# Optimization experiments

Hardware: AMD Instinct MI355X
Metric: run time of the kernel (lower is better)

Reference implementation:

```python
"""Hybrid decoder layer with parallel head groups (Hymba-style integration).

Per layer (pre-RMSNorm, plain residual adds):
  1. mixing sub-layer: one combined input projection D_MODEL -> 4096 columns,
     partitioned into [diff-attn Q | diff-attn K | diff-attn V | pooling input].
     Head group A: causal differential attention (4 heads, NoPE).
     Head group B: causal multi-scale pooling mixer (4 channel groups, windows 2/4/8/16).
     Outputs concatenated over head groups -> one output projection.
  2. cross-attention sub-layer: 4 heads into 256 memory tokens.
  3. dense SwiGLU channel mixer.
Final RMSNorm.

Inputs:  x (BATCH, SEQ, D_MODEL) float32, mem (BATCH, 256, D_MODEL) float32, weights.
Output:  (BATCH, SEQ, D_MODEL).
"""
import math
import jax, jax.numpy as jnp
from jax import lax

D_MODEL = 2048
BATCH = 2
SEQ = 16384
DEPTH = 1

MEM_LEN = 256
D_ATTN = D_MODEL // 2
D_POOL = D_MODEL - D_ATTN
DIFF_HEAD_DIM = 128
N_DIFF_HEADS = D_ATTN // (2 * DIFF_HEAD_DIM)
D_IN = 3 * D_ATTN + D_POOL
POOL_WINDOWS = (2, 4, 8, 16)
N_POOL_GROUPS = len(POOL_WINDOWS)
POOL_GROUP_DIM = D_POOL // N_POOL_GROUPS
N_XATTN_HEADS = 4
XATTN_HEAD_DIM = D_MODEL // N_XATTN_HEADS
D_FF = -(-8 * D_MODEL // (3 * 256)) * 256
Q_BLOCK = 128
EPS = 1e-6
NEG_INF = -1e30


def _lambda_init(layer_idx):
    return 0.8 - 0.6 * math.exp(-0.3 * layer_idx)


def _rmsnorm(x, g):
    x32 = x.astype(jnp.float32)
    y = x32 * lax.rsqrt(jnp.mean(x32 * x32, axis=-1, keepdims=True) + EPS)
    return (y * g.astype(jnp.float32)).astype(x.dtype)


def _diff_attention(q, k, v, lam):
    """Causal differential attention, swept over 128-query blocks.
    q, k: (B, S, H, 2, d)  two query/key halves per head; v: (B, S, H, 2d); lam: scalar.
    Returns (B, S, H, 2d)."""
    B, S, H, _, d = q.shape
    nb = S // Q_BLOCK
    qh = q.transpose(0, 2, 3, 1, 4)
    kh = k.transpose(0, 2, 3, 1, 4)
    vh = v.transpose(0, 2, 1, 3)
    qb = qh.reshape(B, H, 2, nb, Q_BLOCK, d).transpose(3, 0, 1, 2, 4, 5)
    kpos = jnp.arange(S)
    scale = d ** -0.5

    def block(args):
        i, qi = args
        qpos = i * Q_BLOCK + jnp.arange(Q_BLOCK)
        s = jnp.einsum('bhmqd,bhmkd->bhmqk', qi, kh).astype(jnp.float32) * scale
        s = jnp.where(kpos[None, :] <= qpos[:, None], s, NEG_INF)
        p = jax.nn.softmax(s, axis=-1)
        wgt = p[:, :, 0] - lam * p[:, :, 1]
        return jnp.einsum('bhqk,bhkd->bhqd', wgt.astype(vh.dtype), vh)

    o = lax.map(block, (jnp.arange(nb), qb))
    return o.transpose(1, 0, 3, 2, 4).reshape(B, S, H, 2 * d)


def _multiscale_pool(u, w, scale):
    """Causal multi-scale pooling: channel group g takes the trailing mean over
    POOL_WINDOWS[g] positions (cumulative-sum form, fewer positions at the start)
    minus the token itself, then a per-group linear map and per-channel scale.
    u: (B, S, D_POOL); w: (G, Cg, Cg); scale: (D_POOL,)."""
    B, S, C = u.shape
    u32 = u.astype(jnp.float32)
    cs = jnp.concatenate([jnp.zeros((B, 1, C), jnp.float32), jnp.cumsum(u32, axis=1)], axis=1)
    csg = cs.reshape(B, S + 1, N_POOL_GROUPS, POOL_GROUP_DIM)
    ug = u32.reshape(B, S, N_POOL_GROUPS, POOL_GROUP_DIM)
    t = jnp.arange(S)
    outs = []
    for g, wl in enumerate(POOL_WINDOWS):
        upper = csg[:, 1:, g]
        lower = jnp.concatenate([jnp.zeros((B, wl - 1, POOL_GROUP_DIM), jnp.float32),
                                 csg[:, :S - wl + 1, g]], axis=1)
        cnt = jnp.minimum(t + 1, wl).astype(jnp.float32)[None, :, None]
        outs.append((upper - lower) / cnt - ug[:, :, g])
    pooled = jnp.stack(outs, axis=2).astype(u.dtype)
    mixed = jnp.einsum('bsgc,gcd->bsgd', pooled, w)
    return mixed.reshape(B, S, C) * scale


def _cross_attention(h, m, wq, wkv, wo):
    """Multi-head cross-attention from sequence h (B,S,D) into memory m (B,M,D)."""
    B, S, _ = h.shape
    M = m.shape[1]
    q = (h @ wq).reshape(B, S, N_XATTN_HEADS, XATTN_HEAD_DIM)
    kv = (m @ wkv).reshape(B, M, 2, N_XATTN_HEADS, XATTN_HEAD_DIM)
    k, v = kv[:, :, 0], kv[:, :, 1]
    s = jnp.einsum('bshd,bmhd->bhsm', q, k).astype(jnp.float32) * (XATTN_HEAD_DIM ** -0.5)
    p = jax.nn.softmax(s, axis=-1).astype(v.dtype)
    o = jnp.einsum('bhsm,bmhd->bshd', p, v).reshape(B, S, D_MODEL)
    return o @ wo


def _swiglu(h, w_gate, w_up, w_down):
    return (jax.nn.silu(h @ w_gate) * (h @ w_up)) @ w_down


def setup_inputs(seed: int = 0) -> dict:
    key = jax.random.key(seed)
    ks = jax.random.split(key, 24)

    def nrm(k, shape, s):
        return jax.random.normal(k, shape, jnp.float32) * s

    def gain(k, shape):
        return 1.0 + 0.02 * jax.random.normal(k, shape, jnp.float32)

    return {
        "x": nrm(ks[0], (BATCH, SEQ, D_MODEL), 1.0),
        "mem": nrm(ks[1], (BATCH, MEM_LEN, D_MODEL), 1.0),
        "norm_mix": gain(ks[2], (DEPTH, D_MODEL)),
        "w_in": nrm(ks[3], (DEPTH, D_MODEL, D_IN), D_MODEL ** -0.5),
        "lambda_q1": nrm(ks[4], (DEPTH, DIFF_HEAD_DIM), 0.1),
        "lambda_k1": nrm(ks[5], (DEPTH, DIFF_HEAD_DIM), 0.1),
        "lambda_q2": nrm(ks[6], (DEPTH, DIFF_HEAD_DIM), 0.1),
        "lambda_k2": nrm(ks[7], (DEPTH, DIFF_HEAD_DIM), 0.1),
        "subln": gain(ks[8], (DEPTH, 2 * DIFF_HEAD_DIM)),
        "pool_w": nrm(ks[9], (DEPTH, N_POOL_GROUPS, POOL_GROUP_DIM, POOL_GROUP_DIM), POOL_GROUP_DIM ** -0.5),
        "pool_scale": gain(ks[10], (DEPTH, D_POOL)),
        "w_o": nrm(ks[11], (DEPTH, D_MODEL, D_MODEL), D_MODEL ** -0.5),
        "norm_xattn": gain(ks[12], (DEPTH, D_MODEL)),
        "norm_mem": gain(ks[13], (DEPTH, D_MODEL)),
        "wq_x": nrm(ks[14], (DEPTH, D_MODEL, D_MODEL), D_MODEL ** -0.5),
        "wkv_x": nrm(ks[15], (DEPTH, D_MODEL, 2 * D_MODEL), D_MODEL ** -0.5),
        "wo_x": nrm(ks[16], (DEPTH, D_MODEL, D_MODEL), D_MODEL ** -0.5),
        "norm_ffn": gain(ks[17], (DEPTH, D_MODEL)),
        "w_gate": nrm(ks[18], (DEPTH, D_MODEL, D_FF), D_MODEL ** -0.5),
        "w_up": nrm(ks[19], (DEPTH, D_MODEL, D_FF), D_MODEL ** -0.5),
        "w_down": nrm(ks[20], (DEPTH, D_FF, D_MODEL), D_FF ** -0.5),
        "norm_final": gain(ks[21], (D_MODEL,)),
    }


def reference(x, mem, norm_mix, w_in, lambda_q1, lambda_k1, lambda_q2, lambda_k2,
              subln, pool_w, pool_scale, w_o, norm_xattn, norm_mem, wq_x, wkv_x,
              wo_x, norm_ffn, w_gate, w_up, w_down, norm_final):
    B, S, _ = x.shape
    for l in range(DEPTH):
        lam_init = _lambda_init(l)
        h = _rmsnorm(x, norm_mix[l])
        proj = h @ w_in[l]
        q = proj[..., :D_ATTN].reshape(B, S, N_DIFF_HEADS, 2, DIFF_HEAD_DIM)
        k = proj[..., D_ATTN:2 * D_ATTN].reshape(B, S, N_DIFF_HEADS, 2, DIFF_HEAD_DIM)
        v = proj[..., 2 * D_ATTN:3 * D_ATTN].reshape(B, S, N_DIFF_HEADS, 2 * DIFF_HEAD_DIM)
        u = proj[..., 3 * D_ATTN:]
        lam = (jnp.exp(jnp.sum(lambda_q1[l].astype(jnp.float32) * lambda_k1[l].astype(jnp.float32)))
               - jnp.exp(jnp.sum(lambda_q2[l].astype(jnp.float32) * lambda_k2[l].astype(jnp.float32)))
               + lam_init)
        o_attn = _diff_attention(q, k, v, lam)
        o_attn = (_rmsnorm(o_attn, subln[l]) * (1.0 - lam_init)).reshape(B, S, D_ATTN)
        o_pool = _multiscale_pool(u, pool_w[l], pool_scale[l])
        x = x + jnp.concatenate([o_attn, o_pool], axis=-1) @ w_o[l]
        hx = _rmsnorm(x, norm_xattn[l])
        m = _rmsnorm(mem, norm_mem[l])
        x = x + _cross_attention(hx, m, wq_x[l], wkv_x[l], wo_x[l])
        hf = _rmsnorm(x, norm_ffn[l])
        x = x + _swiglu(hf, w_gate[l], w_up[l], w_down[l])
    return _rmsnorm(x, norm_final)
```

## Files before the change

kernel.hip:

```cpp
#include <hip/hip_runtime.h>
#include <hip/hip_bf16.h>
#include <hip/hip_cooperative_groups.h>
#include <cstdio>
#include <cstdint>
namespace cg = cooperative_groups;

#ifndef PROBE_DUP
#define PROBE_DUP -1
#endif
#ifndef PROBE_SEAMS
#define PROBE_SEAMS 0
#endif
#ifndef MK_PER_PHASE
#define MK_PER_PHASE 0
#endif

constexpr int BATCH = 2, SEQ = 16384, DM = 2048, MEM = 256, DIN = 4096, DFF = 5632;
constexpr int M = BATCH * SEQ;
constexpr float EPS = 1e-6f;
constexpr float LAM_INIT = 0.2f;

namespace pg8 {
#define PG8_LAS __attribute__((address_space(3)))
typedef unsigned short bf16_t;
// ... 7 lines not shown
__host__ __device__ __forceinline__ int perm32(int rho) { const int n = rho >> 4, i = rho & 15; return 8 * (i >> 2) + 4 * n + (i & 3); }

struct Unit { int pm, pn, z; };
struct Gemm { const bf16_t* A; const bf16_t* Bt; int lda, ldb, K, ZH; long sAb, sAh, sBb, sBh; };

struct StaticOrder {
    int nM, nN, nwg, G, c;
    __device__ void init(int Mr, int N, int G_, int c_) { nM = Mr / BM; nN = N / BM; nwg = nM * nN; G = G_; c = c_; }
    __device__ bool next(int i, Unit& u) const {
        const long L = (long)i * G + c; if (L >= nwg) return false;
        int wgid = (int)L; { const int q = nwg / NXCD, r = nwg % NXCD, xcd = wgid % NXCD, off = wgid / NXCD; wgid = (xcd < r ? xcd * (q + 1) : r * (q + 1) + (xcd - r) * q) + off; }
        const int nig = WGM * nN, gid = wgid / nig, fm = gid * WGM, gsz = (nM - fm) < WGM ? (nM - fm) : WGM;
        u.pm = fm + ((wgid % nig) % gsz); u.pn = (wgid % nig) / gsz; u.z = 0; return true;
    }
};
struct BatchOrder {
    int nM, nN, nwg, G, c;
    __device__ void init(int Mr, int N, int Z, int G_, int c_) { nM = Mr / BM; nN = N / BM; nwg = nM * nN * Z; G = G_; c = c_; }
    __device__ bool next(int i, Unit& u) const {
        const long L = (long)i * G + c; if (L >= nwg) return false;
        int l = (int)L; u.pn = l % nN; l /= nN; u.pm = l % nM; u.z = l / nM; return true;
    }
};

__device__ __forceinline__ unsigned cvt_pk_bf16(float lo, float hi) { unsigned r; asm volatile("v_cvt_pk_bf16_f32 %0, %1, %2" : "=v"(r) : "v"(lo), "v"(hi)); return r; }

typedef f32x4 Acc[2][2][4][2];

struct EpiBf16 {
    static constexpr bool PERM = true;
// ... 88 lines not shown
#pragma unroll
            for (int m = 0; m < 4; ++m) { bf16_t* rowp = O + (size_t)(row0 + ai * HALF + m * 16) * ldc + col0;
                float h[8];
#pragma unroll
                for (int n = 0; n < 2; ++n)
#pragma unroll
                    for (int e = 0; e < 4; ++e) { const float gt = acc[ai][0][m][n][e], up = acc[ai][1][m][n][e];
                        const float sg = __builtin_amdgcn_rcpf(1.f + __builtin_amdgcn_exp2f(-1.4426950408889634f * gt));
                        h[n * 4 + e] = gt * sg * up; }
                u32x4 w; w.x = cvt_pk_bf16(h[0], h[1]); w.y = cvt_pk_bf16(h[2], h[3]); w.z = cvt_pk_bf16(h[4], h[5]); w.w = cvt_pk_bf16(h[6], h[7]);
                *(u32x4*)rowp = w; }
    }
};
struct EpiSoftmax {
    static constexpr bool PERM = true;
    bf16_t* O; long sOz; float sc2;
    __device__ __forceinline__ void operator()(Acc& acc, const Unit& u, int wr, int wc, int fr, int fq, PG8_LAS unsigned char* xl) const {
        PG8_LAS float* MX = (PG8_LAS float*)xl;
        PG8_LAS float* SMv = (PG8_LAS float*)(xl + 4096);
#pragma unroll
        for (int ai = 0; ai < 2; ++ai)
#pragma unroll
            for (int m = 0; m < 4; ++m) { float mx = -3.0e38f;
#pragma unroll
                for (int bj = 0; bj < 2; ++bj)
#pragma unroll
                    for (int n = 0; n < 2; ++n) { f32x4 s = acc[ai][bj][m][n] * sc2; acc[ai][bj][m][n] = s; mx = fmaxf(mx, fmaxf(fmaxf(s[0], s[1]), fmaxf(s[2], s[3]))); }
                mx = fmaxf(mx, __shfl_xor(mx, 16)); mx = fmaxf(mx, __shfl_xor(mx, 32));
                if (fq == 0) MX[(ai * HALF + wr * 64 + m * 16 + fr) * 4 + wc] = mx; }
        asm volatile("s_waitcnt lgkmcnt(0)" ::: "memory"); __builtin_amdgcn_s_barrier(); asm volatile("" ::: "memory");
#pragma unroll
// ... 7 lines not shown
#pragma unroll
                    for (int n = 0; n < 2; ++n) { f32x4 s = acc[ai][bj][m][n];
#pragma unroll
                        for (int e = 0; e < 4; ++e) { s[e] = __builtin_amdgcn_exp2f(s[e] - rm); sm += s[e]; }
                        acc[ai][bj][m][n] = s; }
                sm += __shfl_xor(sm, 16); sm += __shfl_xor(sm, 32);
                if (fq == 0) SMv[r * 4 + wc] = sm; }
        asm volatile("s_waitcnt lgkmcnt(0)" ::: "memory"); __builtin_amdgcn_s_barrier(); asm volatile("" ::: "memory");
        const int row0 = u.pm * BM + wr * 64 + fr, col0 = wc * 32 + 8 * fq;
        bf16_t* base = O + (size_t)u.z * sOz;
#pragma unroll
        for (int ai = 0; ai < 2; ++ai)
#pragma unroll
            for (int m = 0; m < 4; ++m) { const int r = ai * HALF + wr * 64 + m * 16 + fr;
                const f32x4 q = *(const PG8_LAS f32x4*)(SMv + r * 4); const float inv = 1.0f / ((q[0] + q[1]) + (q[2] + q[3]));
                bf16_t* rowp = base + (size_t)(row0 + ai * HALF + m * 16) * 256 + col0;
#pragma unroll
                for (int bj = 0; bj < 2; ++bj) { const f32x4 v0 = acc[ai][bj][m][0] * inv, v1 = acc[ai][bj][m][1] * inv;
                    u32x4 w; w.x = cvt_pk_bf16(v0[0], v0[1]); w.y = cvt_pk_bf16(v0[2], v0[3]); w.z = cvt_pk_bf16(v1[0], v1[1]); w.w = cvt_pk_bf16(v1[2], v1[3]);
                    *(u32x4*)(rowp + bj * HALF) = w; } }
    }
};

template <class Epi, class Sched, bool ALIGN_EPI>
__device__ __forceinline__ void gemm_phase(PG8_LAS unsigned char* lds, PG8_LAS unsigned char* xl, const Gemm g, const Sched& S, const Epi& E) {
    const int tid = threadIdx.x, wid = __builtin_amdgcn_readfirstlane(tid >> 6), lane = tid & 63, wr = wid >> 2, wc = wid & 3, fr = lane & 15, fq = lane >> 4;
    const int K = g.K, nt = K / BK;
    unsigned voffA[2], voffB[2];
#pragma unroll
    for (int i = 0; i < 2; ++i) { int R, C; stage_rc(tid * 16 + i * 8192, R, C); const int Rb = Epi::PERM ? ((R & ~31) + perm32(R & 31)) : R;
        voffA[i] = (unsigned)(R * g.lda + C) * 2u; voffB[i] = (unsigned)(Rb * g.ldb + C) * 2u; }
// ... 292 lines not shown
        if (last) break;
        cur = nxt; pass = passn; L = Ln;
    }
}
}


namespace att2 {
using namespace att;
constexpr int QB2 = 128;
constexpr int PH = 128;
constexpr long HSTR = (long)SEQ * PH;
constexpr int L_V = 0, L_K = 4 * SHM_V, L_WSF = L_K + 2 * SHM_K, L_XM = L_WSF + 2048, L_XP = L_XM + 2048, L_XL = L_XP + 32768, L_END = L_XL + 1024;
#define KSWZ2(row, colB) ((row) * 256 + ((colB) ^ (((row) & 7) << 4)))
#define SBAR2() __builtin_amdgcn_sched_barrier(0)
struct BlockRef2 { const bf16* Q; const bf16* K; const bf16* V; bf16* O; bf16* C; int P0; int fuse; };

__device__ __forceinline__ void block2(const BlockRef2& cur, char* lds, int wave, float lam, const float* subln) {
    const int lane = (int)__builtin_amdgcn_mbcnt_hi(~0u, __builtin_amdgcn_mbcnt_lo(~0u, 0u)), r32 = lane & 31, hi = lane >> 5, tid = wave * 64 + lane;
    const int rg = wave & 3, c = wave >> 2, pw = wave ^ 4;
    const int NT = (cur.P0 + QB2 - 1) / KVBLK + 1;
    const int qlo = cur.P0 + rg * QBLK, qm = qlo + r32 - 4 * hi;
    char* V_lds = lds + L_V; char* K_lds = lds + L_K;
    float* wsf = (float*)(lds + L_WSF) + wave * 64; float* li_l = wsf; float* al_l = wsf + 32;
    float* xm = (float*)(lds + L_XM);
    char* xp = lds + L_XP;
    float* xl = (float*)(lds + L_XL);
    const int sr = tid >> 4, sc = (tid & 15) * 8, vst0 = v_st(sr, sc), vst1 = v_st(32 + sr, sc), kws = KSWZ2(sr, sc * 2);
    const int vb0 = (int)(uintptr_t)V_lds + c * SHM_V + v_rd_base(lane);
    const bf16* Kh = cur.K; const bf16* Vh = cur.V;
    bf16x8 qr[8];
#pragma unroll
    for (int d0 = 0; d0 < 8; ++d0) qr[d0] = *reinterpret_cast<const bf16x8*>((const char*)(cur.Q + (size_t)(rg * QBLK) * PH) + (unsigned)(r32 * PH + hi * 8) * 2u + d0 * 32);
// ... 98 lines not shown
    PVALL(1, 1);
    l_reg += xl[pw * 32 + r32];
    if (hi == 0) li_l[r32] = l_reg; asm volatile("s_waitcnt lgkmcnt(0)" ::: "memory");
    float rli[16];
#pragma unroll
    for (int r = 0; r < 16; ++r) rli[r] = __builtin_amdgcn_rcpf(li_l[crow(r, hi)]);
    { char* stg = lds + (wave < 4 ? L_V + wave * 8192 : L_K + (wave - 4) * 8192);
      unsigned soff = (unsigned)(4 * hi * 256 + r32 * 2); asm volatile("" : "+v"(soff));
#pragma unroll
      for (int r = 0; r < 16; ++r) { const unsigned orow = (unsigned)((r & 3) + 8 * (r >> 2));
#pragma unroll
          for (int d0 = 0; d0 < 4; ++d0) *(bf16*)(stg + soff + orow * 256u + d0 * 64u) = __float2bfloat16(o[d0][r] * rli[r]); }
      asm volatile("s_waitcnt lgkmcnt(0)" ::: "memory");
      char* Ow = (char*)(cur.O + (size_t)(rg * QBLK) * POUT + c * 128);
      unsigned roff = (unsigned)((lane >> 4) * 256 + (lane & 15) * 16), goff = (unsigned)((lane >> 4) * (POUT * 2) + (lane & 15) * 16); asm volatile("" : "+v"(roff), "+v"(goff));
      if (!cur.fuse) {
#pragma unroll
        for (int i = 0; i < 8; ++i) { const u32x4 v = *(const u32x4*)(stg + roff + i * 1024u); *(u32x4*)(Ow + goff + (unsigned)i * (4u * POUT * 2u)) = v; }
      } else {
        const char* O1w = (const char*)Ow - 512;
        char* Cw = (char*)(cur.C + (size_t)(rg * QBLK) * POUT + c * 128);
        float d[8][8], ps[8];
#pragma unroll
        for (int i = 0; i < 8; ++i) { const u32x4 v2 = *(const u32x4*)(stg + roff + i * 1024u); const u32x4 v1 = *(const u32x4*)(O1w + goff + (unsigned)i * (4u * POUT * 2u));
            float q = 0.f;
#pragma unroll
            for (int e = 0; e < 4; ++e) { const float a = __builtin_bit_cast(float, v1[e] << 16) - lam * __builtin_bit_cast(float, v2[e] << 16);
                const float b2 = __builtin_bit_cast(float, v1[e] & 0xffff0000u) - lam * __builtin_bit_cast(float, v2[e] & 0xffff0000u);
                d[i][2 * e] = a; d[i][2 * e + 1] = b2; q += a * a + b2 * b2; }
            ps[i] = q; }
#pragma unroll
        for (int sh = 1; sh < 16; sh <<= 1) {
#pragma unroll
            for (int i = 0; i < 8; ++i) ps[i] += __shfl_xor(ps[i], sh); }
        float* xq = xm;
        if ((lane & 15) == 0) {
#pragma unroll
            for (int i = 0; i < 8; ++i) xq[wave * 32 + i * 4 + (lane >> 4)] = ps[i]; }
        __syncthreads();
        const f32x4 sg0 = *(const f32x4*)(subln + c * 128 + (lane & 15) * 8), sg1 = *(const f32x4*)(subln + c * 128 + (lane & 15) * 8 + 4);
#pragma unroll
        for (int i = 0; i < 8; ++i) { const float tot = ps[i] + xq[pw * 32 + i * 4 + (lane >> 4)];
            const float rs = rsqrtf(tot * (1.f / 256.f) + 1e-6f) * 0.8f;
            u32x4 w; w.x = cvtpk(d[i][0] * rs * sg0.x, d[i][1] * rs * sg0.y); w.y = cvtpk(d[i][2] * rs * sg0.z, d[i][3] * rs * sg0.w);
            w.z = cvtpk(d[i][4] * rs * sg1.x, d[i][5] * rs * sg1.y); w.w = cvtpk(d[i][6] * rs * sg1.z, d[i][7] * rs * sg1.w);
            *(u32x4*)(Cw + goff + (unsigned)i * (4u * POUT * 2u)) = w; }
      } }
    __syncthreads();
#undef LD16
#undef KLOAD
#undef VLOAD
#undef KWRITE
#undef VWRITE
#undef QKT2
#undef MASKMAX
#undef SOFTMAX
#undef PK4B
#undef FINISH
#undef TRRD2
#undef PV2_D0
#undef PVALL
#undef RESC2
#undef STEP2
#undef QKT2F
#undef SM_DECIDE
#undef SM_EXP4
#undef PVSM
}
__device__ __forceinline__ BlockRef2 make_ref2(int L, int pass, int m, const bf16* PROJ, bf16* O16, bf16* CONCAT) {
    const int p = L & 7, x = L >> 3;
    const int qb = pass ? 127 - x : x;
    const int b = p >> 2, h = p & 3;
    const size_t rb = (size_t)b * SEQ;
    BlockRef2 r;
    const bf16* hb = PROJ + (size_t)b * 24 * HSTR;
    r.Q = hb + (size_t)(h * 2 + m) * HSTR + (size_t)qb * QB2 * PH;
    r.K = hb + (size_t)(8 + h * 2 + m) * HSTR;
    r.V = hb + (size_t)(16 + h * 2) * HSTR;
    r.O = O16 + (rb + (size_t)qb * QB2) * POUT + h * 512 + m * 256;
    r.C = CONCAT + (rb + (size_t)qb * QB2) * POUT + h * 256;
    r.P0 = qb * QB2; r.fuse = m;
    return r;
}
__device__ __forceinline__ void attn_phase2(char* lds, const bf16* PROJ, bf16* O16, bf16* CONCAT, float lam, const float* subln, int G, int w, int wave) {
    for (int L = w; L < 512; L += G)
        for (int pass = 0; pass < 2; ++pass)
            for (int m = 0; m < 2; ++m) { const BlockRef2 cur = make_ref2(L, pass, m, PROJ, O16, CONCAT); block2(cur, lds, wave, lam, subln); }
}
#undef KSWZ2
#undef SBAR2
}

constexpr size_t MiB = 1u << 20;
constexpr size_t WS_WIN = 1 * MiB;
constexpr size_t WS_WO = 17 * MiB;
constexpr size_t WS_WQX = 25 * MiB;
constexpr size_t WS_WKV = 33 * MiB;
constexpr size_t WS_WOX = 49 * MiB;
constexpr size_t WS_WGU = 57 * MiB;
constexpr size_t WS_WDN = 101 * MiB;
constexpr size_t WS_WPOOL = 123 * MiB;
constexpr size_t WS_MN = 124 * MiB;
constexpr size_t WS_KX = 126 * MiB;
constexpr size_t WS_VXT = 128 * MiB;
constexpr size_t WS_HN = 144 * MiB;
constexpr size_t WS_PROJ = 272 * MiB;
constexpr size_t WS_O16 = 528 * MiB;
constexpr size_t WS_POOLED = 656 * MiB;
constexpr size_t WS_CONCAT = 720 * MiB;
constexpr size_t WS_QX = 272 * MiB;
constexpr size_t WS_PSC = 400 * MiB;
constexpr size_t WS_OX = 528 * MiB;
constexpr size_t WS_HID = 272 * MiB;
constexpr size_t WS_XB = 848 * MiB;
constexpr size_t WS_END = 976 * MiB;

constexpr int LDS_BYTES = 147456;
constexpr int XL_OFF = 131072;
constexpr int NPHASE = 14;

typedef unsigned short bf16r;
typedef float f32x4 __attribute__((ext_vector_type(4)));
typedef unsigned v4u __attribute__((ext_vector_type(4)));
typedef unsigned v2u __attribute__((ext_vector_type(2)));
#define LAS __attribute__((address_space(3)))

__device__ __forceinline__ unsigned f2bf(float f) { unsigned u = __builtin_bit_cast(unsigned, f); return (u + 0x7fffu + ((u >> 16) & 1u)) >> 16; }
__device__ __forceinline__ unsigned pk2(float lo, float hi) { return f2bf(lo) | (f2bf(hi) << 16); }
__device__ __forceinline__ float bf2f(unsigned short b) { return __builtin_bit_cast(float, (unsigned)b << 16); }
__device__ __forceinline__ float wave_sum(float v) {
// ... 145 lines not shown
                __builtin_amdgcn_fence(__ATOMIC_ACQUIRE, "agent"); asm volatile("s_waitcnt vmcnt(0)" ::: "memory"); } \
            __syncthreads(); } while (0)
#define SEAM(k) do { if (IN(k) && IN((k) + 1)) { if ((k) == 0) { asm volatile("s_waitcnt vmcnt(0)" ::: "memory"); cg::this_grid().sync(); } else { CBAR(); } } } while (0)

    if (lo == 0 && hi > 1 && bx == 0 && tid == 0) __hip_atomic_store((unsigned*)AWS(), 0u, __ATOMIC_RELAXED, __HIP_MEMORY_SCOPE_AGENT);
    if (IN(0)) {
        unsigned char* const ws_ = AWS(); bf16r* const WIN = (bf16r*)(ws_ + WS_WIN); bf16r* const WO = (bf16r*)(ws_ + WS_WO); bf16r* const WQX = (bf16r*)(ws_ + WS_WQX); bf16r* const WKV = (bf16r*)(ws_ + WS_WKV); bf16r* const WOX = (bf16r*)(ws_ + WS_WOX); bf16r* const WGU = (bf16r*)(ws_ + WS_WGU); bf16r* const WDN = (bf16r*)(ws_ + WS_WDN); bf16r* const WPOOL = (bf16r*)(ws_ + WS_WPOOL); bf16r* const MN = (bf16r*)(ws_ + WS_MN); bf16r* const HN = (bf16r*)(ws_ + WS_HN);

        LAS float* scr = (LAS float*)(ldsl + wave * 16384);
        constexpr int I_IN = 32 * 128, I_SQ = 32 * 64, I_KV = 32 * 128, I_G = 32 * 176, I_DN = 88 * 64, I_P = 4 * 4 * 8;
        constexpr int NITEMS = I_IN + 3 * I_SQ + I_KV + 2 * I_G + I_DN + I_P;
        for (int it = gw; it < NITEMS; it += NGW) {
            int r = it;
            if (r < I_IN) { const int kb = r / 128, nb = r % 128; transpose_item(AIN(3), DIN, WIN, DM, 64 * kb, 32 * nb, 32 * nb, scr, lane); continue; } r -= I_IN;
            if (r < I_SQ) { const int kb = r / 64, nb = r % 64; transpose_item(AIN(11), DM, WO, DM, 64 * kb, 32 * nb, 32 * nb, scr, lane); continue; } r -= I_SQ;
            if (r < I_SQ) { const int kb = r / 64, nb = r % 64; transpose_item(AIN(14), DM, WQX, DM, 64 * kb, 32 * nb, 32 * nb, scr, lane); continue; } r -= I_SQ;
            if (r < I_KV) { const int kb = r / 128, nb = r % 128; transpose_item(AIN(15), 2 * DM, WKV, DM, 64 * kb, 32 * nb, 32 * nb, scr, lane); continue; } r -= I_KV;
            if (r < I_SQ) { const int kb = r / 64, nb = r % 64; transpose_item(AIN(16), DM, WOX, DM, 64 * kb, 32 * nb, 32 * nb, scr, lane); continue; } r -= I_SQ;
            if (r < I_G) { const int kb = r / 176, nb = r % 176, n0 = 32 * nb; transpose_item(AIN(18), DFF, WGU, DM, 64 * kb, n0, 256 * (n0 >> 7) + (n0 & 127), scr, lane); continue; } r -= I_G;
            if (r < I_G) { const int kb = r / 176, nb = r % 176, n0 = 32 * nb; transpose_item(AIN(19), DFF, WGU, DM, 64 * kb, n0, 256 * (n0 >> 7) + 128 + (n0 & 127), scr, lane); continue; } r -= I_G;
            if (r < I_DN) { const int kb = r / 64, nb = r % 64; transpose_item(AIN(20), DM, WDN, DFF, 64 * kb, 32 * nb, 32 * nb, scr, lane); continue; } r -= I_DN;
            { const int gidx = r / 32, q = r % 32, kb = q / 8, nb = q % 8; transpose_item(AIN(9) + (size_t)gidx * 65536, 256, WPOOL + (size_t)gidx * 65536, 256, 64 * kb, 32 * nb, 32 * nb, scr, lane); }
        }
        { const float* xin = AIN(0); const float* gin = AIN(2); for (int m = gw * 4; m < M; m += NGW * 4) rms_rows_f32_to_bf16<4>(xin, gin, HN, m, lane); }
        for (int m = gw; m < BATCH * MEM; m += NGW) rms_row_bf16(AIN(1) + (size_t)m * DM, AIN(13), MN + (size_t)m * DM, lane);
        __syncthreads();
    }
    SEAM(0);
    if (IN(1)) {
        unsigned char* const ws_ = AWS(); bf16r* const HN = (bf16r*)(ws_ + WS_HN); bf16r* const WIN = (bf16r*)(ws_ + WS_WIN); bf16r* const PROJ = (bf16r*)(ws_ + WS_PROJ);

        pg8::Gemm g{HN, WIN, DM, DM, DM, 1, 0, 0, 0, 0}; pg8::StaticOrder S; S.init(M, DIN, G, bx);
        pg8::EpiProj E{PROJ, PROJ + (size_t)192 * 1024 * 1024 / 2};
        pg8::gemm_phase<pg8::EpiProj, pg8::StaticOrder, true>(ldsl, ldsl + XL_OFF, g, S, E);
    }
    SEAM(1);
    if (IN(1) && IN(2)) { for (int ps_ = 0; ps_ < PROBE_SEAMS; ++ps_) CBAR(); }
    if (IN(2)) {
// ... 23 lines not shown
                    for (int e = 0; e < 4; ++e) { u0[2 * e] = __builtin_bit_cast(float, w[e] << 16); u0[2 * e + 1] = __builtin_bit_cast(float, w[e] & 0xffff0000u); }
#pragma unroll
                    for (int e = 0; e < 8; ++e) sacc[e] += u0[e];
                    const float ic = 1.0f / (float)(full ? wl : t + 1);
                    v4u o;
#pragma unroll
                    for (int e = 0; e < 4; ++e) o[e] = pk2(sacc[2 * e] * ic - u0[2 * e], sacc[2 * e + 1] * ic - u0[2 * e + 1]);
                    *(v4u*)(op + (size_t)i * 1024) = o;
                    if (full) {
#pragma unroll
                        for (int e = 0; e < 4; ++e) { sacc[2 * e] -= __builtin_bit_cast(float, wo[e] << 16); sacc[2 * e + 1] -= __builtin_bit_cast(float, wo[e] & 0xffff0000u); } }
                }
            }
        }
        __syncthreads();
        { const float* lq1 = AIN(4); const float* lk1 = AIN(5); const float* lq2 = AIN(6); const float* lk2 = AIN(7);
          const float s1 = wave_sum(lq1[lane] * lk1[lane] + lq1[lane + 64] * lk1[lane + 64]);
          const float s2 = wave_sum(lq2[lane] * lk2[lane] + lq2[lane + 64] * lk2[lane + 64]);
          const float lam = __expf(s1) - __expf(s2) + LAM_INIT;
          att2::attn_phase2((char*)lds, (const att::bf16*)PROJ, (att::bf16*)O16, (att::bf16*)(ws_ + WS_CONCAT), lam, AIN(8), G, bx, wave); }
        __syncthreads();
    }
    SEAM(2);
    if (IN(3)) {
        unsigned char* const ws_ = AWS(); bf16r* const O16 = (bf16r*)(ws_ + WS_O16); bf16r* const CONCAT = (bf16r*)(ws_ + WS_CONCAT); bf16r* const POOLED = (bf16r*)(ws_ + WS_POOLED); bf16r* const WPOOL = (bf16r*)(ws_ + WS_WPOOL); bf16r* const MN = (bf16r*)(ws_ + WS_MN); bf16r* const WKV = (bf16r*)(ws_ + WS_WKV); bf16r* const KX = (bf16r*)(ws_ + WS_KX); bf16r* const VXT = (bf16r*)(ws_ + WS_VXT);

        {
            pg8::Gemm g{POOLED, WPOOL, 1024, 256, 256, 1, 256, 0, 65536, 0}; pg8::BatchOrder S; S.init(M, 256, 4, G, bx);
            pg8::EpiBf16 E{CONCAT + 1024, DM, 1, 256, 0, AIN(10), 256};
            pg8::gemm_phase<pg8::EpiBf16, pg8::BatchOrder, true>(ldsl, ldsl + XL_OFF, g, S, E);
        }
        {
            pg8::Gemm g{MN, WKV, DM, DM, DM, 1, 0, 0, 0, 0}; pg8::StaticOrder S; S.init(BATCH * MEM, DM, G, bx);
            pg8::EpiBf16 E{KX, DM, 1, 0, 0, nullptr, 0};
            pg8::gemm_phase<pg8::EpiBf16, pg8::StaticOrder, true>(ldsl, ldsl + XL_OFF, g, S, E);
        }
        {
            pg8::Gemm g{WKV + (size_t)DM * DM, MN, DM, DM, DM, 1, 0, 0, 0, 0}; pg8::StaticOrder S; S.init(DM, BATCH * MEM, G, G - 1 - bx);
            pg8::EpiBf16 E{VXT, BATCH * MEM, 1, 0, 0, nullptr, 0};
            pg8::gemm_phase<pg8::EpiBf16, pg8::StaticOrder, true>(ldsl, ldsl + XL_OFF, g, S, E);
        }
    }
    SEAM(3);
    if (IN(4)) {
        unsigned char* const ws_ = AWS(); bf16r* const CONCAT = (bf16r*)(ws_ + WS_CONCAT); bf16r* const WO = (bf16r*)(ws_ + WS_WO); float* const xres = AOUT();

        pg8::Gemm g{CONCAT, WO, DM, DM, DM, 1, 0, 0, 0, 0}; pg8::StaticOrder S; S.init(M, DM, G, bx);
        pg8::EpiResX<false, true> E{AIN(0), ws_ + WS_XB, DM};
        pg8::gemm_phase<pg8::EpiResX<false, true>, pg8::StaticOrder, true>(ldsl, ldsl + XL_OFF, g, S, E);
    }
    SEAM(4);
    if (IN(5)) {
        unsigned char* const ws_ = AWS(); bf16r* const HN = (bf16r*)(ws_ + WS_HN); float* const xres = AOUT();
 { const float* gin = AIN(12); for (int m = gw * 4; m < M; m += NGW * 4) rms_rows_bf16<4, false>((const bf16r*)(ws_ + WS_XB), gin, HN, m, lane); } }
    SEAM(5);
    if (IN(6)) {
        unsigned char* const ws_ = AWS(); bf16r* const HN = (bf16r*)(ws_ + WS_HN); bf16r* const WQX = (bf16r*)(ws_ + WS_WQX); bf16r* const QX = (bf16r*)(ws_ + WS_QX);

        pg8::Gemm g{HN, WQX, DM, DM, DM, 1, 0, 0, 0, 0}; pg8::StaticOrder S; S.init(M, DM, G, bx);
        pg8::EpiBf16 E{QX, DM, 1, 0, 0, nullptr, 0};
        pg8::gemm_phase<pg8::EpiBf16, pg8::StaticOrder, true>(ldsl, ldsl + XL_OFF, g, S, E);
    }
    SEAM(6);
    if (IN(7)) {
        unsigned char* const ws_ = AWS(); bf16r* const QX = (bf16r*)(ws_ + WS_QX); bf16r* const KX = (bf16r*)(ws_ + WS_KX); bf16r* const PSC = (bf16r*)(ws_ + WS_PSC);

        pg8::Gemm g{QX, KX, DM, DM, 512, 4, (long)SEQ * DM, 512, (long)MEM * DM, 512}; pg8::BatchOrder S; S.init(SEQ, MEM, 8, G, bx);
        pg8::EpiSoftmax E{PSC, (long)SEQ * MEM, 0.044194173824159216f * 1.4426950408889634f};
        pg8::gemm_phase<pg8::EpiSoftmax, pg8::BatchOrder, true>(ldsl, ldsl + XL_OFF, g, S, E);
    }
    SEAM(7);
    if (IN(8)) {
        unsigned char* const ws_ = AWS(); bf16r* const PSC = (bf16r*)(ws_ + WS_PSC); bf16r* const VXT = (bf16r*)(ws_ + WS_VXT); bf16r* const OX = (bf16r*)(ws_ + WS_OX);

        pg8::Gemm g{PSC, VXT, MEM, BATCH * MEM, MEM, 4, (long)4 * SEQ * MEM, (long)SEQ * MEM, MEM, (long)512 * (BATCH * MEM)}; pg8::BatchOrder S; S.init(SEQ, 512, 8, G, bx);
        pg8::EpiBf16 E{OX, DM, 4, (long)SEQ * DM, 512, nullptr, 0};
        pg8::gemm_phase<pg8::EpiBf16, pg8::BatchOrder, true>(ldsl, ldsl + XL_OFF, g, S, E);
    }
    SEAM(8);
    if (IN(9)) {
        unsigned char* const ws_ = AWS(); bf16r* const OX = (bf16r*)(ws_ + WS_OX); bf16r* const WOX = (bf16r*)(ws_ + WS_WOX); float* const xres = AOUT();

        pg8::Gemm g{OX, WOX, DM, DM, DM, 1, 0, 0, 0, 0}; pg8::StaticOrder S; S.init(M, DM, G, bx);
        pg8::EpiResX<true, true> E{ws_ + WS_XB, ws_ + WS_XB, DM};
        pg8::gemm_phase<pg8::EpiResX<true, true>, pg8::StaticOrder, true>(ldsl, ldsl + XL_OFF, g, S, E);
    }
    SEAM(9);
    if (IN(10)) {
        unsigned char* const ws_ = AWS(); bf16r* const HN = (bf16r*)(ws_ + WS_HN); float* const xres = AOUT();
 { const float* gin = AIN(17); for (int m = gw * 4; m < M; m += NGW * 4) rms_rows_bf16<4, false>((const bf16r*)(ws_ + WS_XB), gin, HN, m, lane); } }
    SEAM(10);
    if (IN(11)) {
        unsigned char* const ws_ = AWS(); bf16r* const HN = (bf16r*)(ws_ + WS_HN); bf16r* const WGU = (bf16r*)(ws_ + WS_WGU); bf16r* const HID = (bf16r*)(ws_ + WS_HID);

        pg8::Gemm g{HN, WGU, DM, DM, DM, 1, 0, 0, 0, 0}; pg8::StaticOrder S; S.init(M, 2 * DFF, G, bx);
        pg8::EpiSwiGLU E{HID, DFF};
        pg8::gemm_phase<pg8::EpiSwiGLU, pg8::StaticOrder, true>(ldsl, ldsl + XL_OFF, g, S, E);
    }
    SEAM(11);
    if (IN(12)) {
// ... 49 lines not shown
```

Measured before the change: 5.863 ms.

## Fold cross-attention Q/K and V/O projections into per-batch precomputed weight products

Precomputes Wq·K^T per head and batch, and V·Wo per head, from the small memory tokens. This removes the large M×DM×DM query projection and the output projection over the 32K query rows, replacing them with a direct HN×(Wq K^T) score GEMM and a PSC×(VWo) residual GEMM. It also moves the differential-attention lambda combine and subln RMSNorm out of the attention kernel into a separate row pass, and simplifies the attention scheduling to 1024 items. The cost is extra small GEMMs, a different bf16 rounding order, and another pass over O16.

After: 5.556 ms, median of 2. 1.06x faster.

```diff
diff --git a/kernel.hip b/kernel.hip
--- a/kernel.hip
+++ b/kernel.hip
@@ -45,6 +45,10 @@
         u.pm = fm + ((wgid % nig) % gsz); u.pn = (wgid % nig) / gsz; u.z = 0; return true;
     }
 };
+struct StaticOrderZ : StaticOrder {
+    int zdiv;
+    __device__ bool next(int i, Unit& u) const { if (!StaticOrder::next(i, u)) return false; u.z = u.pm / zdiv; return true; }
+};
 struct BatchOrder {
     int nM, nN, nwg, G, c;
     __device__ void init(int Mr, int N, int Z, int G_, int c_) { nM = Mr / BM; nN = N / BM; nwg = nM * nN * Z; G = G_; c = c_; }
@@ -163,7 +167,7 @@
 };
 struct EpiSoftmax {
     static constexpr bool PERM = true;
-    bf16_t* O; long sOz; float sc2;
+    bf16_t* O; long sOz; float sc2; int ldc;
     __device__ __forceinline__ void operator()(Acc& acc, const Unit& u, int wr, int wc, int fr, int fq, PG8_LAS unsigned char* xl) const {
         PG8_LAS float* MX = (PG8_LAS float*)xl;
         PG8_LAS float* SMv = (PG8_LAS float*)(xl + 4096);
@@ -201,7 +205,7 @@
 #pragma unroll
             for (int m = 0; m < 4; ++m) { const int r = ai * HALF + wr * 64 + m * 16 + fr;
                 const f32x4 q = *(const PG8_LAS f32x4*)(SMv + r * 4); const float inv = 1.0f / ((q[0] + q[1]) + (q[2] + q[3]));
-                bf16_t* rowp = base + (size_t)(row0 + ai * HALF + m * 16) * 256 + col0;
+                bf16_t* rowp = base + (size_t)(row0 + ai * HALF + m * 16) * ldc + u.pn * BM + col0;
 #pragma unroll
                 for (int bj = 0; bj < 2; ++bj) { const f32x4 v0 = acc[ai][bj][m][0] * inv, v1 = acc[ai][bj][m][1] * inv;
                     u32x4 w; w.x = cvt_pk_bf16(v0[0], v0[1]); w.y = cvt_pk_bf16(v0[2], v0[3]); w.z = cvt_pk_bf16(v1[0], v1[1]); w.w = cvt_pk_bf16(v1[2], v1[3]);
@@ -524,9 +528,9 @@
 constexpr int L_V = 0, L_K = 4 * SHM_V, L_WSF = L_K + 2 * SHM_K, L_XM = L_WSF + 2048, L_XP = L_XM + 2048, L_XL = L_XP + 32768, L_END = L_XL + 1024;
 #define KSWZ2(row, colB) ((row) * 256 + ((colB) ^ (((row) & 7) << 4)))
 #define SBAR2() __builtin_amdgcn_sched_barrier(0)
-struct BlockRef2 { const bf16* Q; const bf16* K; const bf16* V; bf16* O; bf16* C; int P0; int fuse; };
-
-__device__ __forceinline__ void block2(const BlockRef2& cur, char* lds, int wave, float lam, const float* subln) {
+struct BlockRef2 { const bf16* Q; const bf16* K; const bf16* V; bf16* O; int P0; };
+
+__device__ __forceinline__ void block2(const BlockRef2& cur, char* lds, int wave) {
     const int lane = (int)__builtin_amdgcn_mbcnt_hi(~0u, __builtin_amdgcn_mbcnt_lo(~0u, 0u)), r32 = lane & 31, hi = lane >> 5, tid = wave * 64 + lane;
     const int rg = wave & 3, c = wave >> 2, pw = wave ^ 4;
     const int NT = (cur.P0 + QB2 - 1) / KVBLK + 1;
@@ -655,38 +659,8 @@
       asm volatile("s_waitcnt lgkmcnt(0)" ::: "memory");
       char* Ow = (char*)(cur.O + (size_t)(rg * QBLK) * POUT + c * 128);
       unsigned roff = (unsigned)((lane >> 4) * 256 + (lane & 15) * 16), goff = (unsigned)((lane >> 4) * (POUT * 2) + (lane & 15) * 16); asm volatile("" : "+v"(roff), "+v"(goff));
-      if (!cur.fuse) {
-#pragma unroll
-        for (int i = 0; i < 8; ++i) { const u32x4 v = *(const u32x4*)(stg + roff + i * 1024u); *(u32x4*)(Ow + goff + (unsigned)i * (4u * POUT * 2u)) = v; }
-      } else {
-        const char* O1w = (const char*)Ow - 512;
-        char* Cw = (char*)(cur.C + (size_t)(rg * QBLK) * POUT + c * 128);
-        float d[8][8], ps[8];
-#pragma unroll
-        for (int i = 0; i < 8; ++i) { const u32x4 v2 = *(const u32x4*)(stg + roff + i * 1024u); const u32x4 v1 = *(const u32x4*)(O1w + goff + (unsigned)i * (4u * POUT * 2u));
-            float q = 0.f;
-#pragma unroll
-            for (int e = 0; e < 4; ++e) { const float a = __builtin_bit_cast(float, v1[e] << 16) - lam * __builtin_bit_cast(float, v2[e] << 16);
-                const float b2 = __builtin_bit_cast(float, v1[e] & 0xffff0000u) - lam * __builtin_bit_cast(float, v2[e] & 0xffff0000u);
-                d[i][2 * e] = a; d[i][2 * e + 1] = b2; q += a * a + b2 * b2; }
-            ps[i] = q; }
-#pragma unroll
-        for (int sh = 1; sh < 16; sh <<= 1) {
-#pragma unroll
-            for (int i = 0; i < 8; ++i) ps[i] += __shfl_xor(ps[i], sh); }
-        float* xq = xm;
-        if ((lane & 15) == 0) {
-#pragma unroll
-            for (int i = 0; i < 8; ++i) xq[wave * 32 + i * 4 + (lane >> 4)] = ps[i]; }
-        __syncthreads();
-        const f32x4 sg0 = *(const f32x4*)(subln + c * 128 + (lane & 15) * 8), sg1 = *(const f32x4*)(subln + c * 128 + (lane & 15) * 8 + 4);
-#pragma unroll
-        for (int i = 0; i < 8; ++i) { const float tot = ps[i] + xq[pw * 32 + i * 4 + (lane >> 4)];
-            const float rs = rsqrtf(tot * (1.f / 256.f) + 1e-6f) * 0.8f;
-            u32x4 w; w.x = cvtpk(d[i][0] * rs * sg0.x, d[i][1] * rs * sg0.y); w.y = cvtpk(d[i][2] * rs * sg0.z, d[i][3] * rs * sg0.w);
-            w.z = cvtpk(d[i][4] * rs * sg1.x, d[i][5] * rs * sg1.y); w.w = cvtpk(d[i][6] * rs * sg1.z, d[i][7] * rs * sg1.w);
-            *(u32x4*)(Cw + goff + (unsigned)i * (4u * POUT * 2u)) = w; }
-      } }
+#pragma unroll
+      for (int i = 0; i < 8; ++i) { const u32x4 v = *(const u32x4*)(stg + roff + i * 1024u); *(u32x4*)(Ow + goff + (unsigned)i * (4u * POUT * 2u)) = v; } }
     __syncthreads();
 #undef LD16
 #undef KLOAD
@@ -708,10 +682,10 @@
 #undef SM_EXP4
 #undef PVSM
 }
-__device__ __forceinline__ BlockRef2 make_ref2(int L, int pass, int m, const bf16* PROJ, bf16* O16, bf16* CONCAT) {
-    const int p = L & 7, x = L >> 3;
+__device__ __forceinline__ BlockRef2 make_ref2(int L, int pass, const bf16* PROJ, bf16* O16) {
+    const int xcd = L & 7, kk = L >> 3, p = xcd * 2 + (kk & 1), x = kk >> 1;
     const int qb = pass ? 127 - x : x;
-    const int b = p >> 2, h = p & 3;
+    const int b = p >> 3, h = (p >> 1) & 3, m = p & 1;
     const size_t rb = (size_t)b * SEQ;
     BlockRef2 r;
     const bf16* hb = PROJ + (size_t)b * 24 * HSTR;
@@ -719,14 +693,12 @@
     r.K = hb + (size_t)(8 + h * 2 + m) * HSTR;
     r.V = hb + (size_t)(16 + h * 2) * HSTR;
     r.O = O16 + (rb + (size_t)qb * QB2) * POUT + h * 512 + m * 256;
-    r.C = CONCAT + (rb + (size_t)qb * QB2) * POUT + h * 256;
-    r.P0 = qb * QB2; r.fuse = m;
+    r.P0 = qb * QB2;
     return r;
 }
-__device__ __forceinline__ void attn_phase2(char* lds, const bf16* PROJ, bf16* O16, bf16* CONCAT, float lam, const float* subln, int G, int w, int wave) {
-    for (int L = w; L < 512; L += G)
-        for (int pass = 0; pass < 2; ++pass)
-            for (int m = 0; m < 2; ++m) { const BlockRef2 cur = make_ref2(L, pass, m, PROJ, O16, CONCAT); block2(cur, lds, wave, lam, subln); }
+__device__ __forceinline__ void attn_phase2(char* lds, const bf16* PROJ, bf16* O16, int G, int w, int wave) {
+    for (int L = w; L < 1024; L += G)
+        for (int pass = 0; pass < 2; ++pass) { const BlockRef2 cur = make_ref2(L, pass, PROJ, O16); block2(cur, lds, wave); }
 }
 #undef KSWZ2
 #undef SBAR2
@@ -754,7 +726,9 @@
 constexpr size_t WS_OX = 528 * MiB;
 constexpr size_t WS_HID = 272 * MiB;
 constexpr size_t WS_XB = 848 * MiB;
-constexpr size_t WS_END = 976 * MiB;
+constexpr size_t WS_WQK = 130 * MiB;
+constexpr size_t WS_VWT = 976 * MiB;
+constexpr size_t WS_END = 984 * MiB;
 
 constexpr int LDS_BYTES = 147456;
 constexpr int XL_OFF = 131072;
@@ -930,7 +904,7 @@
             int r = it;
             if (r < I_IN) { const int kb = r / 128, nb = r % 128; transpose_item(AIN(3), DIN, WIN, DM, 64 * kb, 32 * nb, 32 * nb, scr, lane); continue; } r -= I_IN;
             if (r < I_SQ) { const int kb = r / 64, nb = r % 64; transpose_item(AIN(11), DM, WO, DM, 64 * kb, 32 * nb, 32 * nb, scr, lane); continue; } r -= I_SQ;
-            if (r < I_SQ) { const int kb = r / 64, nb = r % 64; transpose_item(AIN(14), DM, WQX, DM, 64 * kb, 32 * nb, 32 * nb, scr, lane); continue; } r -= I_SQ;
+            if (r < I_SQ) { continue; } r -= I_SQ;
             if (r < I_KV) { const int kb = r / 128, nb = r % 128; transpose_item(AIN(15), 2 * DM, WKV, DM, 64 * kb, 32 * nb, 32 * nb, scr, lane); continue; } r -= I_KV;
             if (r < I_SQ) { const int kb = r / 64, nb = r % 64; transpose_item(AIN(16), DM, WOX, DM, 64 * kb, 32 * nb, 32 * nb, scr, lane); continue; } r -= I_SQ;
             if (r < I_G) { const int kb = r / 176, nb = r % 176, n0 = 32 * nb; transpose_item(AIN(18), DFF, WGU, DM, 64 * kb, n0, 256 * (n0 >> 7) + (n0 & 127), scr, lane); continue; } r -= I_G;
@@ -938,6 +912,8 @@
             if (r < I_DN) { const int kb = r / 64, nb = r % 64; transpose_item(AIN(20), DM, WDN, DFF, 64 * kb, 32 * nb, 32 * nb, scr, lane); continue; } r -= I_DN;
             { const int gidx = r / 32, q = r % 32, kb = q / 8, nb = q % 8; transpose_item(AIN(9) + (size_t)gidx * 65536, 256, WPOOL + (size_t)gidx * 65536, 256, 64 * kb, 32 * nb, 32 * nb, scr, lane); }
         }
+        { const f32x4* src = (const f32x4*)AIN(14); v4u* dst = (v4u*)WQX;
+          for (int i = bx * 512 + tid; i < DM * DM / 8; i += G * 512) { const f32x4 a0 = src[2 * i], a1 = src[2 * i + 1]; v4u w; w.x = pk2(a0.x, a0.y); w.y = pk2(a0.z, a0.w); w.z = pk2(a1.x, a1.y); w.w = pk2(a1.z, a1.w); dst[i] = w; } }
         { const float* xin = AIN(0); const float* gin = AIN(2); for (int m = gw * 4; m < M; m += NGW * 4) rms_rows_f32_to_bf16<4>(xin, gin, HN, m, lane); }
         for (int m = gw; m < BATCH * MEM; m += NGW) rms_row_bf16(AIN(1) + (size_t)m * DM, AIN(13), MN + (size_t)m * DM, lane);
         __syncthreads();
@@ -991,30 +967,45 @@
             }
         }
         __syncthreads();
-        { const float* lq1 = AIN(4); const float* lk1 = AIN(5); const float* lq2 = AIN(6); const float* lk2 = AIN(7);
-          const float s1 = wave_sum(lq1[lane] * lk1[lane] + lq1[lane + 64] * lk1[lane + 64]);
-          const float s2 = wave_sum(lq2[lane] * lk2[lane] + lq2[lane + 64] * lk2[lane + 64]);
-          const float lam = __expf(s1) - __expf(s2) + LAM_INIT;
-          att2::attn_phase2((char*)lds, (const att::bf16*)PROJ, (att::bf16*)O16, (att::bf16*)(ws_ + WS_CONCAT), lam, AIN(8), G, bx, wave); }
+        att2::attn_phase2((char*)lds, (const att::bf16*)PROJ, (att::bf16*)O16, G, bx, wave);
         __syncthreads();
     }
     SEAM(2);
     if (IN(3)) {
         unsigned char* const ws_ = AWS(); bf16r* const O16 = (bf16r*)(ws_ + WS_O16); bf16r* const CONCAT = (bf16r*)(ws_ + WS_CONCAT); bf16r* const POOLED = (bf16r*)(ws_ + WS_POOLED); bf16r* const WPOOL = (bf16r*)(ws_ + WS_WPOOL); bf16r* const MN = (bf16r*)(ws_ + WS_MN); bf16r* const WKV = (bf16r*)(ws_ + WS_WKV); bf16r* const KX = (bf16r*)(ws_ + WS_KX); bf16r* const VXT = (bf16r*)(ws_ + WS_VXT);
 
+        {
+            const float* lq1 = AIN(4); const float* lk1 = AIN(5); const float* lq2 = AIN(6); const float* lk2 = AIN(7); const float* subln = AIN(8);
+            const float s1 = wave_sum(lq1[lane] * lk1[lane] + lq1[lane + 64] * lk1[lane + 64]);
+            const float s2 = wave_sum(lq2[lane] * lk2[lane] + lq2[lane + 64] * lk2[lane + 64]);
+            const float lam = __expf(s1) - __expf(s2) + LAM_INIT;
+            const f32x4 sg = *((const f32x4*)subln + lane);
+            for (int m = gw; m < M; m += NGW) {
+                const bf16r* orow = O16 + (size_t)m * 2048; bf16r* crow_ = CONCAT + (size_t)m * 2048;
+#pragma unroll
+                for (int h = 0; h < 4; ++h) {
+                    const v2u w1 = *(const v2u*)(orow + h * 512 + 4 * lane), w2 = *(const v2u*)(orow + h * 512 + 256 + 4 * lane);
+                    float d[4];
+                    d[0] = __builtin_bit_cast(float, w1.x << 16) - lam * __builtin_bit_cast(float, w2.x << 16);
+                    d[1] = __builtin_bit_cast(float, w1.x & 0xffff0000u) - lam * __builtin_bit_cast(float, w2.x & 0xffff0000u);
+                    d[2] = __builtin_bit_cast(float, w1.y << 16) - lam * __builtin_bit_cast(float, w2.y << 16);
+                    d[3] = __builtin_bit_cast(float, w1.y & 0xffff0000u) - lam * __builtin_bit_cast(float, w2.y & 0xffff0000u);
+                    const float ss = wave_sum((d[0] * d[0] + d[1] * d[1]) + (d[2] * d[2] + d[3] * d[3]));
+                    const float rstd = rsqrtf(ss * (1.f / 256.f) + EPS) * (1.0f - LAM_INIT);
+                    v2u o; o.x = pk2(d[0] * rstd * sg.x, d[1] * rstd * sg.y); o.y = pk2(d[2] * rstd * sg.z, d[3] * rstd * sg.w);
+                    *(v2u*)(crow_ + h * 256 + 4 * lane) = o;
+                }
+            }
+        }
+        __syncthreads();
         {
             pg8::Gemm g{POOLED, WPOOL, 1024, 256, 256, 1, 256, 0, 65536, 0}; pg8::BatchOrder S; S.init(M, 256, 4, G, bx);
             pg8::EpiBf16 E{CONCAT + 1024, DM, 1, 256, 0, AIN(10), 256};
             pg8::gemm_phase<pg8::EpiBf16, pg8::BatchOrder, true>(ldsl, ldsl + XL_OFF, g, S, E);
         }
         {
-            pg8::Gemm g{MN, WKV, DM, DM, DM, 1, 0, 0, 0, 0}; pg8::StaticOrder S; S.init(BATCH * MEM, DM, G, bx);
-            pg8::EpiBf16 E{KX, DM, 1, 0, 0, nullptr, 0};
-            pg8::gemm_phase<pg8::EpiBf16, pg8::StaticOrder, true>(ldsl, ldsl + XL_OFF, g, S, E);
-        }
-        {
-            pg8::Gemm g{WKV + (size_t)DM * DM, MN, DM, DM, DM, 1, 0, 0, 0, 0}; pg8::StaticOrder S; S.init(DM, BATCH * MEM, G, G - 1 - bx);
-            pg8::EpiBf16 E{VXT, BATCH * MEM, 1, 0, 0, nullptr, 0};
+            pg8::Gemm g{MN, WKV, DM, DM, DM, 1, 0, 0, 0, 0}; pg8::StaticOrder S; S.init(BATCH * MEM, 2 * DM, G, bx);
+            pg8::EpiBf16 E{KX, 2 * DM, 1, 0, 0, nullptr, 0};
             pg8::gemm_phase<pg8::EpiBf16, pg8::StaticOrder, true>(ldsl, ldsl + XL_OFF, g, S, E);
         }
     }
@@ -1029,38 +1020,29 @@
     SEAM(4);
     if (IN(5)) {
         unsigned char* const ws_ = AWS(); bf16r* const HN = (bf16r*)(ws_ + WS_HN); float* const xres = AOUT();
- { const float* gin = AIN(12); for (int m = gw * 4; m < M; m += NGW * 4) rms_rows_bf16<4, false>((const bf16r*)(ws_ + WS_XB), gin, HN, m, lane); } }
+ { const float* gin = AIN(12); for (int m = gw * 4; m < M; m += NGW * 4) rms_rows_bf16<4, false>((const bf16r*)(ws_ + WS_XB), gin, HN, m, lane); }
+        bf16r* const KV = (bf16r*)(ws_ + WS_KX); bf16r* const WQN = (bf16r*)(ws_ + WS_WQX); bf16r* const WOXt = (bf16r*)(ws_ + WS_WOX);
+        __syncthreads();
+        {   pg8::Gemm g{KV, WQN, 2 * DM, DM, 512, 4, (long)MEM * 2 * DM, 512, 0, 512}; pg8::BatchOrder S; S.init(MEM, DM, 8, G, bx);
+            pg8::EpiBf16 E{(bf16r*)(ws_ + WS_WQK), DM, 4, (long)1024 * DM, (long)MEM * DM, nullptr, 0};
+            pg8::gemm_phase<pg8::EpiBf16, pg8::BatchOrder, true>(ldsl, ldsl + XL_OFF, g, S, E); }
+        {   pg8::Gemm g{WOXt, KV + 2048, DM, 2 * DM, 512, 4, 0, 512, (long)MEM * 2 * DM, 512}; pg8::BatchOrder S; S.init(DM, MEM, 8, G, G - 1 - bx);
+            pg8::EpiBf16 E{(bf16r*)(ws_ + WS_VWT), 1024, 4, (long)DM * 1024, MEM, nullptr, 0};
+            pg8::gemm_phase<pg8::EpiBf16, pg8::BatchOrder, true>(ldsl, ldsl + XL_OFF, g, S, E); }
+    }
     SEAM(5);
     if (IN(6)) {
-        unsigned char* const ws_ = AWS(); bf16r* const HN = (bf16r*)(ws_ + WS_HN); bf16r* const WQX = (bf16r*)(ws_ + WS_WQX); bf16r* const QX = (bf16r*)(ws_ + WS_QX);
-
-        pg8::Gemm g{HN, WQX, DM, DM, DM, 1, 0, 0, 0, 0}; pg8::StaticOrder S; S.init(M, DM, G, bx);
-        pg8::EpiBf16 E{QX, DM, 1, 0, 0, nullptr, 0};
-        pg8::gemm_phase<pg8::EpiBf16, pg8::StaticOrder, true>(ldsl, ldsl + XL_OFF, g, S, E);
+        unsigned char* const ws_ = AWS(); bf16r* const HN = (bf16r*)(ws_ + WS_HN); bf16r* const PSC = (bf16r*)(ws_ + WS_PSC);
+        pg8::Gemm g{HN, (bf16r*)(ws_ + WS_WQK), DM, DM, DM, 1, 0, 0, (long)1024 * DM, 0}; pg8::StaticOrderZ S; S.init(M, 1024, G, bx); S.zdiv = SEQ / 256;
+        pg8::EpiSoftmax E{PSC, 0, 0.044194173824159216f * 1.4426950408889634f, 1024};
+        pg8::gemm_phase<pg8::EpiSoftmax, pg8::StaticOrderZ, true>(ldsl, ldsl + XL_OFF, g, S, E);
     }
     SEAM(6);
-    if (IN(7)) {
-        unsigned char* const ws_ = AWS(); bf16r* const QX = (bf16r*)(ws_ + WS_QX); bf16r* const KX = (bf16r*)(ws_ + WS_KX); bf16r* const PSC = (bf16r*)(ws_ + WS_PSC);
-
-        pg8::Gemm g{QX, KX, DM, DM, 512, 4, (long)SEQ * DM, 512, (long)MEM * DM, 512}; pg8::BatchOrder S; S.init(SEQ, MEM, 8, G, bx);
-        pg8::EpiSoftmax E{PSC, (long)SEQ * MEM, 0.044194173824159216f * 1.4426950408889634f};
-        pg8::gemm_phase<pg8::EpiSoftmax, pg8::BatchOrder, true>(ldsl, ldsl + XL_OFF, g, S, E);
-    }
-    SEAM(7);
-    if (IN(8)) {
-        unsigned char* const ws_ = AWS(); bf16r* const PSC = (bf16r*)(ws_ + WS_PSC); bf16r* const VXT = (bf16r*)(ws_ + WS_VXT); bf16r* const OX = (bf16r*)(ws_ + WS_OX);
-
-        pg8::Gemm g{PSC, VXT, MEM, BATCH * MEM, MEM, 4, (long)4 * SEQ * MEM, (long)SEQ * MEM, MEM, (long)512 * (BATCH * MEM)}; pg8::BatchOrder S; S.init(SEQ, 512, 8, G, bx);
-        pg8::EpiBf16 E{OX, DM, 4, (long)SEQ * DM, 512, nullptr, 0};
-        pg8::gemm_phase<pg8::EpiBf16, pg8::BatchOrder, true>(ldsl, ldsl + XL_OFF, g, S, E);
-    }
-    SEAM(8);
     if (IN(9)) {
-        unsigned char* const ws_ = AWS(); bf16r* const OX = (bf16r*)(ws_ + WS_OX); bf16r* const WOX = (bf16r*)(ws_ + WS_WOX); float* const xres = AOUT();
-
-        pg8::Gemm g{OX, WOX, DM, DM, DM, 1, 0, 0, 0, 0}; pg8::StaticOrder S; S.init(M, DM, G, bx);
+        unsigned char* const ws_ = AWS(); bf16r* const PSC = (bf16r*)(ws_ + WS_PSC);
+        pg8::Gemm g{PSC, (bf16r*)(ws_ + WS_VWT), 1024, 1024, 1024, 1, 0, 0, (long)DM * 1024, 0}; pg8::StaticOrderZ S; S.init(M, DM, G, bx); S.zdiv = SEQ / 256;
         pg8::EpiResX<true, true> E{ws_ + WS_XB, ws_ + WS_XB, DM};
-        pg8::gemm_phase<pg8::EpiResX<true, true>, pg8::StaticOrder, true>(ldsl, ldsl + XL_OFF, g, S, E);
+        pg8::gemm_phase<pg8::EpiResX<true, true>, pg8::StaticOrderZ, true>(ldsl, ldsl + XL_OFF, g, S, E);
     }
     SEAM(9);
     if (IN(10)) {
```
